# Performance work log

Measured on AMD Instinct MI355X. Metric: run time of the kernel, lower is better.

The kernel has to match this reference:

```python
import jax, jax.numpy as jnp
from jax import lax
import numpy as np

D_MODEL = 1024
BATCH = 2
SEQ = 8192
DEPTH = 1
DEC_BATCH = 128
DEC_SEQ = 8
PAST_LEN = 2048
PAGE_SIZE = 128

H_FOX = 8
DH_FOX = 64
FOX_BLOCK = 128
FOX_BIAS_CENTER = 2.0
H_GLA = 4
DK_GLA = 64
DV_GLA = 128
GLA_GATE_RANK = 16
GLA_TAU = 16.0
GLA_CHUNK = 64
N_MEM = 256
H_MEM = 4
DH_MEM = D_MODEL // H_MEM
N_KEYS = 128
N_EXPERTS = N_KEYS * N_KEYS
H_PEER = 8
D_KEY = 256
PEER_TOPK = 16
PEER_BLOCK = 256

EPS = 1e-6
NEG_INF = -1e30
FOX_W = H_FOX * DH_FOX
GLA_KW = H_GLA * DK_GLA
GLA_VW = H_GLA * DV_GLA
MIX_W = FOX_W + GLA_VW
IN_SIZES = (FOX_W, FOX_W, FOX_W, H_FOX, GLA_KW, GLA_KW, GLA_VW, GLA_GATE_RANK, GLA_VW)
D_IN = sum(IN_SIZES)


def rmsnorm(x, g):
    xf = x.astype(jnp.float32)
    y = xf * lax.rsqrt(jnp.mean(xf * xf, axis=-1, keepdims=True) + EPS)
    return (y * g.astype(jnp.float32)).astype(x.dtype)


def mixer_inputs(h, w_in, b_fox_f, w_gla_gate2, b_gla_gate):
    B, L, _ = h.shape
    splits = [int(s) for s in np.cumsum(IN_SIZES)[:-1]]
    fq, fk, fv, ff, gq, gk, gv, gg, gr = jnp.split(h @ w_in, splits, axis=-1)
    fq = fq.reshape(B, L, H_FOX, DH_FOX)
    fk = fk.reshape(B, L, H_FOX, DH_FOX)
    fv = fv.reshape(B, L, H_FOX, DH_FOX)
    logf = jax.nn.log_sigmoid((ff + b_fox_f).astype(jnp.float32))
    gq = gq.reshape(B, L, H_GLA, DK_GLA) * (DK_GLA ** -0.5)
    gk = gk.reshape(B, L, H_GLA, DK_GLA)
    gv = gv.reshape(B, L, H_GLA, DV_GLA)
    z = (gg @ w_gla_gate2 + b_gla_gate).astype(jnp.float32)
    log_a = (jax.nn.log_sigmoid(z) / GLA_TAU).reshape(B, L, H_GLA, DK_GLA)
    return fq, fk, fv, logf, gq, gk, gv, log_a, gr


def fox_prompt(q, k, v, logf):
    B, L, H, Dh = q.shape
    scale = Dh ** -0.5
    c_t = jnp.cumsum(logf, axis=1).transpose(0, 2, 1)
    nb = L // FOX_BLOCK
    qb = q.reshape(B, nb, FOX_BLOCK, H, Dh).transpose(1, 0, 2, 3, 4)
    cb = c_t.reshape(B, H, nb, FOX_BLOCK).transpose(2, 0, 1, 3)
    starts = jnp.arange(nb, dtype=jnp.int32) * FOX_BLOCK
    k_pos = jnp.arange(L, dtype=jnp.int32)

    def block(args):
        qi, ci, s0 = args
        s = jnp.einsum('bqhd,bkhd->bhqk', qi, k).astype(jnp.float32) * scale
        s = s + ci[..., :, None] - c_t[:, :, None, :]
        q_pos = s0 + jnp.arange(FOX_BLOCK, dtype=jnp.int32)
        s = jnp.where(k_pos[None, :] <= q_pos[:, None], s, NEG_INF)
        p = jax.nn.softmax(s, axis=-1).astype(v.dtype)
        return jnp.einsum('bhqk,bkhd->bqhd', p, v)

    o = lax.map(block, (qb, cb, starts))
    return o.transpose(1, 0, 2, 3, 4).reshape(B, L, H * Dh)


def fox_sample(q, k, v, logf, k_past, v_past, logf_past):
    B, L, H, Dh = q.shape
    P = k_past.shape[1]
    scale = Dh ** -0.5
    c_past = jnp.cumsum(logf_past.astype(jnp.float32), axis=1).transpose(0, 2, 1)
    c_new = c_past[:, :, -1:] + jnp.cumsum(logf, axis=1).transpose(0, 2, 1)
    s_past = jnp.einsum('bqhd,bkhd->bhqk', q, k_past).astype(jnp.float32) * scale
    s_past = s_past + c_new[..., :, None] - c_past[:, :, None, :]
    s_new = jnp.einsum('bqhd,bkhd->bhqk', q, k).astype(jnp.float32) * scale
    s_new = s_new + c_new[..., :, None] - c_new[:, :, None, :]
    s_new = jnp.where(jnp.tril(jnp.ones((L, L), dtype=bool)), s_new, NEG_INF)
    p = jax.nn.softmax(jnp.concatenate([s_past, s_new], axis=-1), axis=-1).astype(v.dtype)
    o = jnp.einsum('bhqk,bkhd->bqhd', p[..., :P], v_past) + jnp.einsum('bhqk,bkhd->bqhd', p[..., P:], v)
    return o.reshape(B, L, H * Dh)


def gla_chunk_size(L):
    return GLA_CHUNK if L % GLA_CHUNK == 0 else L


def gla_chunked(q, k, v, log_a, s0, chunk):
    B, L, H, dk = q.shape
    dv = v.shape[-1]
    n = L // chunk

    def blk(t):
        return t.astype(jnp.float32).reshape(B, n, chunk, H, t.shape[-1]).transpose(0, 3, 1, 2, 4)

    q, k, v, la = blk(q), blk(k), blk(v), blk(log_a)
    b = jnp.cumsum(la, axis=3)
    b_last = b[:, :, :, -1:, :]
    q_dec = q * jnp.exp(b)
    att = jnp.einsum('bhncd,bhnsd->bhncs', q_dec, k * jnp.exp(-b))
    att = jnp.where(jnp.tril(jnp.ones((chunk, chunk), dtype=bool)), att, 0.0)
    o_intra = jnp.einsum('bhncs,bhnse->bhnce', att, v)
    chunk_kv = jnp.einsum('bhnsd,bhnse->nbhde', k * jnp.exp(b_last - b), v)
    decay = jnp.exp(b_last[:, :, :, 0, :]).transpose(2, 0, 1, 3)

    def step(S, inp):
        dec, kv = inp
        return dec[..., None] * S + kv, S

    s_final, s_prev = lax.scan(step, s0.astype(jnp.float32), (decay, chunk_kv))
    o_inter = jnp.einsum('bhncd,nbhde->bhnce', q_dec, s_prev)
    o = (o_intra + o_inter).transpose(0, 2, 3, 1, 4).reshape(B, L, H, dv)
    return o, s_final


def mix_out(fox_o, gla_o, gr, g_gla_out, w_out):
    B, L = fox_o.shape[:2]
    gla_n = rmsnorm(gla_o, g_gla_out.reshape(H_GLA, DV_GLA)).reshape(B, L, GLA_VW)
    gla_n = gla_n * jax.nn.silu(gr.astype(jnp.float32))
    merged = jnp.concatenate([fox_o, gla_n.astype(fox_o.dtype)], axis=-1)
    return merged @ w_out


def memory_kv(mem, g_mem, w_mem_k, w_mem_v):
    B, M, _ = mem.shape
    m = rmsnorm(mem, g_mem)
    return (m @ w_mem_k).reshape(B, M, H_MEM, DH_MEM), (m @ w_mem_v).reshape(B, M, H_MEM, DH_MEM)


def cross_attn(h, mk, mv, w_q, w_o):
    B, L, _ = h.shape
    q = (h @ w_q).reshape(B, L, H_MEM, DH_MEM)
    s = jnp.einsum('blhd,bmhd->bhlm', q, mk).astype(jnp.float32) * (DH_MEM ** -0.5)
    p = jax.nn.softmax(s, axis=-1).astype(mv.dtype)
    o = jnp.einsum('bhlm,bmhd->blhd', p, mv).reshape(B, L, H_MEM * DH_MEM)
    return o @ w_o


def peer_ffn(h, w_q, subkeys, u, v):
    shp = h.shape
    hf = h.reshape(-1, shp[-1])
    T = hf.shape[0]
    pad = (-T) % PEER_BLOCK
    hp = jnp.pad(hf, ((0, pad), (0, 0))).reshape(-1, PEER_BLOCK, shp[-1])

    def block(hb):
        q = (hb @ w_q).reshape(PEER_BLOCK, H_PEER, 2, D_KEY // 2)
        s1 = jnp.einsum('thd,kd->thk', q[:, :, 0], subkeys[0]).astype(jnp.float32)
        s2 = jnp.einsum('thd,kd->thk', q[:, :, 1], subkeys[1]).astype(jnp.float32)
        v1, i1 = lax.top_k(s1, PEER_TOPK)
        v2, i2 = lax.top_k(s2, PEER_TOPK)
        cand = (v1[..., :, None] + v2[..., None, :]).reshape(PEER_BLOCK, H_PEER, PEER_TOPK * PEER_TOPK)
        sc, ci = lax.top_k(cand, PEER_TOPK)
        e = (jnp.take_along_axis(i1, ci // PEER_TOPK, axis=-1) * N_KEYS
             + jnp.take_along_axis(i2, ci % PEER_TOPK, axis=-1))
        g = jax.nn.softmax(sc, axis=-1)
        a = jax.nn.gelu(jnp.einsum('thkd,td->thk', u[e], hb).astype(jnp.float32))
        w = (g * a).astype(hb.dtype)
        return jnp.einsum('thk,thkd->td', w, v[e])

    out = lax.map(block, hp).reshape(-1, shp[-1])[:T]
    return out.reshape(shp)


def setup_inputs(seed: int = 0) -> dict:
    key = jax.random.key(seed)
    ks = iter(jax.random.split(key, 32))

    def nrm(shape, scale):
        return jax.random.normal(next(ks), shape, jnp.float32) * scale

    def gain(shape):
        return 1.0 + nrm(shape, 0.02)

    n_pages = PAST_LEN // PAGE_SIZE
    n_pool = (DEC_BATCH * n_pages * 5) // 4
    x_prompt = nrm((BATCH, SEQ, D_MODEL), 1.0)
    x_sample = nrm((DEC_BATCH, DEC_SEQ, D_MODEL), 1.0)
    cache_fox_k = nrm((DEPTH, n_pool, PAGE_SIZE, H_FOX, DH_FOX), 1.0)
    cache_fox_v = nrm((DEPTH, n_pool, PAGE_SIZE, H_FOX, DH_FOX), 1.0)
    cache_fox_logf = jax.nn.log_sigmoid(FOX_BIAS_CENTER + nrm((DEPTH, n_pool, PAGE_SIZE, H_FOX), 1.0))
    state_gla = nrm((DEPTH, DEC_BATCH, H_GLA, DK_GLA, DV_GLA), 1.0)
    cache_mem_k = nrm((DEPTH, DEC_BATCH, N_MEM, H_MEM, DH_MEM), 1.0)
    cache_mem_v = nrm((DEPTH, DEC_BATCH, N_MEM, H_MEM, DH_MEM), 1.0)
    page_table = jax.random.permutation(next(ks), n_pool)[:DEC_BATCH * n_pages]
    page_table = page_table.reshape(DEC_BATCH, n_pages).astype(jnp.int32)
    mem_prompt = nrm((BATCH, N_MEM, D_MODEL), 1.0)
    return {
        'x_prompt': x_prompt,
        'x_sample': x_sample,
        'cache_fox_k': cache_fox_k,
        'cache_fox_v': cache_fox_v,
        'cache_fox_logf': cache_fox_logf,
        'state_gla': state_gla,
        'cache_mem_k': cache_mem_k,
        'cache_mem_v': cache_mem_v,
        'page_table': page_table,
        'mem_prompt': mem_prompt,
        'g_mix': gain((DEPTH, D_MODEL)),
        'w_in': nrm((DEPTH, D_MODEL, D_IN), D_MODEL ** -0.5),
        'b_fox_f': FOX_BIAS_CENTER + nrm((DEPTH, H_FOX), 0.1),
        'w_gla_gate2': nrm((DEPTH, GLA_GATE_RANK, GLA_KW), GLA_GATE_RANK ** -0.5),
        'b_gla_gate': nrm((DEPTH, GLA_KW), 0.1),
        'g_gla_out': gain((DEPTH, GLA_VW)),
        'w_out': nrm((DEPTH, MIX_W, D_MODEL), MIX_W ** -0.5),
        'g_cross': gain((DEPTH, D_MODEL)),
        'g_mem': gain((DEPTH, D_MODEL)),
        'w_mem_k': nrm((DEPTH, D_MODEL, H_MEM * DH_MEM), D_MODEL ** -0.5),
        'w_mem_v': nrm((DEPTH, D_MODEL, H_MEM * DH_MEM), D_MODEL ** -0.5),
        'w_cross_q': nrm((DEPTH, D_MODEL, H_MEM * DH_MEM), D_MODEL ** -0.5),
        'w_cross_o': nrm((DEPTH, H_MEM * DH_MEM, D_MODEL), D_MODEL ** -0.5),
        'g_ffn': gain((DEPTH, D_MODEL)),
        'peer_w_q': nrm((DEPTH, D_MODEL, H_PEER * D_KEY), D_MODEL ** -0.5),
        'peer_subkeys': nrm((DEPTH, 2, N_KEYS, D_KEY // 2), (D_KEY // 2) ** -0.5),
        'peer_u': nrm((DEPTH, N_EXPERTS, D_MODEL), D_MODEL ** -0.5),
        'peer_v': nrm((DEPTH, N_EXPERTS, D_MODEL), D_MODEL ** -0.5),
        'g_final': gain((D_MODEL,)),
    }


def reference(x_prompt, x_sample, cache_fox_k, cache_fox_v, cache_fox_logf, state_gla,
              cache_mem_k, cache_mem_v, page_table, mem_prompt, g_mix, w_in, b_fox_f,
              w_gla_gate2, b_gla_gate, g_gla_out, w_out, g_cross, g_mem, w_mem_k, w_mem_v,
              w_cross_q, w_cross_o, g_ffn, peer_w_q, peer_subkeys, peer_u, peer_v, g_final):
    xp, xs = x_prompt, x_sample
    Bp, Lp = xp.shape[:2]
    Bs, Ls = xs.shape[:2]
    fk_p, fv_p, fl_p, gs_p, mk_p, mv_p = [], [], [], [], [], []
    fk_s, fv_s, fl_s, gs_s = [], [], [], []
# ... rest of the reference not shown
```

## Files before the change

kernel.hip:

```cpp
#define PH_MAX 13
#include <hip/hip_runtime.h>
#include <cstdio>
#include <cstdint>

namespace pg8 {
#define PG8_LAS __attribute__((address_space(3)))
typedef unsigned short bf16_t;
typedef short bf16x8 __attribute__((ext_vector_type(8)));
typedef float f32x4 __attribute__((ext_vector_type(4)));
typedef unsigned u32x4 __attribute__((ext_vector_type(4)));
typedef unsigned u32x2 __attribute__((ext_vector_type(2)));
constexpr int BM = 256, BK = 64, HALF = 128, HTB = HALF * BK * 2  , STAGE_BYTES = 8 * HTB, NXCD = 8, WGM = 8;

__host__ __device__ __forceinline__ int lds_byte(int r, int c) { const int st = (r >> 4) * 2 + (c >> 5), rr = r & 15, cc = c & 31, ob = rr * 64 + cc * 2; return st * 1024 + (ob ^ (((ob >> 9) & 1) << 5)); }
__host__ __device__ __forceinline__ void stage_rc(int b, int& R, int& C) { const int st = b / 1024, sb = b % 1024, swz = sb ^ (((sb >> 9) & 1) << 5); R = (st >> 1) * 16 + swz / 64; C = (st & 1) * 32 + (swz % 64) / 2; }

struct Unit { int pm, pn; };
struct Gemm { const bf16_t* A; const bf16_t* Bt; int lda, ldb, K; };

struct StaticOrder {
    int nM, nN, nwg, G, c;
    __host__ __device__ void init(int M, int N, int G_, int c_) { nM = M / BM; nN = N / BM; nwg = nM * nN; G = G_; c = c_; }
    __host__ __device__ bool next(int i, Unit& u) const {
        const long L = (long)i * G + c; if (L >= nwg) return false;
// ... 1019 lines not shown
#else
#pragma unroll 1
    for (int pp = 1; pp >= 0; --pp) { const int p = pp ? (NPAGES - 1 - F.wave) : F.wave;
        const int pg = __builtin_amdgcn_readfirstlane(pt[bs * NPAGES + p]);
        const float* Kb = (const float*)a.in[I_CFK] + ((size_t)pg * PAGE * 8 + h) * 64; const float* Vb = (const float*)a.in[I_CFV] + ((size_t)pg * PAGE * 8 + h) * 64;
        dec_page_fox(w, qa, Kb, Vb, (const float*)(ws + WS_SUF) + (size_t)(bs * 8 + h) * PASTL + p * PAGE, __builtin_bit_cast(float, __builtin_amdgcn_ds_bpermute(p << 2, __builtin_bit_cast(int, spx))), PL, ln); }
#endif
    dec_park<64>(w, CB + F.wave * WSTR, ln);
    __syncthreads();
    dec_combine<64>(F.wave * 64 + ln, CB, (bf16*)(ws + WS_MERGED) + (size_t)(TP + bs * LS) * DM + h * 64, DM);
    __syncthreads();
}
__device__ __forceinline__ void cross_sample_unit(const Frame& F, const Args& a, int u) {
    unsigned char* ws = a.ws; const int bs = u >> 2, h = u & 3;
    LAS float* PL = (LAS float*)F.lds + F.wave * DEC_PL; LAS float* CB = (LAS float*)F.lds + 8 * DEC_PL; constexpr int WSTR = 16 + 8 * 256;
    bf16x8 qa[8]; dec_load_q<256>(qa, (const bf16*)(ws + WS_QC) + (size_t)(TP + bs * LS) * DM + h * 256, DM, F.lane);
    DecW<256> w; dec_init(w);
    const float* Kb = (const float*)a.in[I_CMK] + ((size_t)(bs * 256 + F.wave * 32) * 4 + h) * 256; const float* Vb = (const float*)a.in[I_CMV] + ((size_t)(bs * 256 + F.wave * 32) * 4 + h) * 256;
#pragma unroll 1
    for (int c = 0; c < 2; ++c) dec_chunk<256, 1, 0>(w, qa, Kb + (size_t)c * 16 * 1024, Vb + (size_t)c * 16 * 1024, 1024, nullptr, 0.f, PL, F.lane);
    dec_park<256>(w, CB + F.wave * WSTR, F.lane);
    __syncthreads();
    dec_combine<256>(F.tid, CB, (bf16*)(ws + WS_OC) + (size_t)(TP + bs * LS) * DM + h * 256, DM);
    __syncthreads();
}


__device__ __forceinline__ void gla_g3_unit(const Frame& F, const Args& a, int u) {
    unsigned char* ws = a.ws;
    const int b = u >> 9, h = (u >> 7) & 3, n = u & 127; const int row0 = b * SEQ + n * 64;
    LAS float* QDT = (LAS float*)F.lds; LAS float* KIT = QDT + 4352; LAS float* LA = KIT + 4352; LAS float* ATT = LA; LAS float* VS = LA + 4352; LAS float* SP = VS + 8192;
#pragma unroll
    for (int i = 0; i < 16; ++i) { const int e = F.tid + NTHR * i; VS[e] = ((const float*)(ws + WS_GV))[(size_t)(row0 + (e >> 7)) * 512 + h * 128 + (e & 127)];
        SP[e] = ((const float*)(ws + WS_GKV))[((size_t)((b * 4 + h) * 128 + n) * 64) * 128 + e]; }
#pragma unroll
    for (int i = 0; i < 8; ++i) { const int e = F.tid + NTHR * i, t = e >> 6, dk = e & 63; const size_t gi = (size_t)(row0 + t) * 256 + h * 64 + dk;
        const float bb = ((const float*)(ws + WS_BB))[gi];
        QDT[dk * 68 + t] = ((const float*)(ws + WS_GQ))[gi] * __expf(bb); KIT[dk * 68 + t] = ((const float*)(ws + WS_GK))[gi] * __expf(-bb); }
    __syncthreads();
    {
        const int tp = F.tid & 31, sq = F.tid >> 5; float acc[2][4];
#pragma unroll
        for (int i = 0; i < 2; ++i)
#pragma unroll
            for (int j = 0; j < 4; ++j) acc[i][j] = 0.f;
        if (4 * sq <= 2 * tp + 1) {
#pragma unroll 8
            for (int dk = 0; dk < 64; ++dk) { const f32x2 q2 = *(const LAS f32x2*)(QDT + dk * 68 + 2 * tp); const f32x4 k4 = *(const LAS f32x4*)(KIT + dk * 68 + 4 * sq);
#pragma unroll
                for (int j = 0; j < 4; ++j) { acc[0][j] += q2.x * k4[j]; acc[1][j] += q2.y * k4[j]; } }
        }
#pragma unroll
        for (int j = 0; j < 4; ++j) { const int s = 4 * sq + j; f32x2 o; o.x = (s <= 2 * tp) ? acc[0][j] : 0.f; o.y = (s <= 2 * tp + 1) ? acc[1][j] : 0.f; *(LAS f32x2*)(ATT + s * 68 + 2 * tp) = o; }
    }
    __syncthreads();
    {
        const int dvq = F.tid & 31, tq = F.tid >> 5; float acc[4][4];
#pragma unroll
        for (int i = 0; i < 4; ++i)
#pragma unroll
            for (int j = 0; j < 4; ++j) acc[i][j] = 0.f;
#pragma unroll 8
        for (int s = 0; s < 64; ++s) { const f32x4 v4 = *(const LAS f32x4*)(VS + s * 128 + 4 * dvq), a4 = *(const LAS f32x4*)(ATT + s * 68 + 4 * tq);
#pragma unroll
            for (int i = 0; i < 4; ++i)
#pragma unroll
                for (int j = 0; j < 4; ++j) acc[i][j] += a4[i] * v4[j]; }
#pragma unroll 8
        for (int dk = 0; dk < 64; ++dk) { const f32x4 v4 = *(const LAS f32x4*)(SP + dk * 128 + 4 * dvq), a4 = *(const LAS f32x4*)(QDT + dk * 68 + 4 * tq);
#pragma unroll
            for (int i = 0; i < 4; ++i)
#pragma unroll
                for (int j = 0; j < 4; ++j) acc[i][j] += a4[i] * v4[j]; }
        __syncthreads();
#pragma unroll
        for (int i = 0; i < 4; ++i) *(LAS f32x4*)(VS + (4 * tq + i) * 128 + 4 * dvq) = (f32x4){acc[i][0], acc[i][1], acc[i][2], acc[i][3]};
    }
    __syncthreads();
#pragma unroll
    for (int rr = 0; rr < 8; ++rr) { const int t = F.wave * 8 + rr; const float v0 = VS[t * 128 + F.lane], v1 = VS[t * 128 + 64 + F.lane];
        const float r = rsqrtf(wave_sum(v0 * v0 + v1 * v1) * (1.f / 128.f) + EPS);
        const float* ggo = (const float*)a.in[I_GGO] + h * 128; const float* gr = (const float*)(ws + WS_GR) + (size_t)(row0 + t) * 512 + h * 128;
        bf16* mo = (bf16*)(ws + WS_MERGED) + (size_t)(row0 + t) * DM + 512 + h * 128;
        mo[F.lane] = (bf16)f2bf(v0 * r * ggo[F.lane] * silu(gr[F.lane])); mo[64 + F.lane] = (bf16)f2bf(v1 * r * ggo[64 + F.lane] * silu(gr[64 + F.lane])); }
    __syncthreads();
}

struct EpiSoftmaxP {
    static constexpr bool PERM = false, AFTER_DRAIN = true;
    const LAS unsigned long long* argp;
    __device__ __forceinline__ void fused(f32x4 (&acc)[2][2][4][2], const Unit&, int wr, int wc, int fr, int fq, PG8_LAS unsigned char* lds, int wid, int lane) const {
        LAS float* PM = (LAS float*)lds; LAS float* PS = PM + 1024;
        const int ub = (int)blockIdx.x; const int ldp = DM;
        bf16* P = (bf16*)((unsigned char*)ld_ptr(argp + N_INPUTS + 1) + WS_PC) + ((size_t)((ub >> 7) & 1) * SEQ + (ub & 31) * 256) * DM + ((ub >> 5) & 3) * 256;
        { int t2 = lane_id(); asm volatile("" : "+v"(t2)); fr = t2 & 15; fq = (t2 >> 4) & 3; }
#pragma unroll
        for (int ai = 0; ai < 2; ++ai)
#pragma unroll
            for (int m = 0; m < 4; ++m) { float mx = -INFINITY;
#pragma unroll
                for (int bj = 0; bj < 2; ++bj)
#pragma unroll
                    for (int n = 0; n < 2; ++n) { const f32x4 x = acc[ai][bj][m][n]; mx = fmaxf(mx, fmaxf(fmaxf(x[0], x[1]), fmaxf(x[2], x[3]))); }
                mx = fmaxf(mx, __shfl_xor(mx, 16)); mx = fmaxf(mx, __shfl_xor(mx, 32));
                if (fq == 0) PM[(ai * 128 + wr * 64 + m * 16 + fr) * 4 + wc] = mx; }
        asm volatile("s_waitcnt lgkmcnt(0)" ::: "memory"); __builtin_amdgcn_s_barrier(); asm volatile("" ::: "memory");
#pragma unroll
        for (int ai = 0; ai < 2; ++ai)
#pragma unroll
            for (int m = 0; m < 4; ++m) { const int r = ai * 128 + wr * 64 + m * 16 + fr; const f32x4 pm = *(const LAS f32x4*)(PM + r * 4);
                const float M = fmaxf(fmaxf(pm[0], pm[1]), fmaxf(pm[2], pm[3])); float s = 0.f;
#pragma unroll
                for (int bj = 0; bj < 2; ++bj)
#pragma unroll
                    for (int n = 0; n < 2; ++n) { f32x4 x = acc[ai][bj][m][n]; x[0] = fexp2(x[0] - M); x[1] = fexp2(x[1] - M); x[2] = fexp2(x[2] - M); x[3] = fexp2(x[3] - M); acc[ai][bj][m][n] = x; s += (x[0] + x[1]) + (x[2] + x[3]); }
                s += __shfl_xor(s, 16); s += __shfl_xor(s, 32);
                if (fq == 0) PS[r * 4 + wc] = s; }
        asm volatile("s_waitcnt lgkmcnt(0)" ::: "memory"); __builtin_amdgcn_s_barrier(); asm volatile("" ::: "memory");
#pragma unroll
        for (int ai = 0; ai < 2; ++ai)
#pragma unroll
            for (int m = 0; m < 4; ++m) { const int r = ai * 128 + wr * 64 + m * 16 + fr; const f32x4 ps = *(const LAS f32x4*)(PS + r * 4); const float inv = 1.f / ((ps[0] + ps[1]) + (ps[2] + ps[3]));
#pragma unroll
                for (int bj = 0; bj < 2; ++bj)
#pragma unroll
                    for (int n = 0; n < 2; ++n) { const f32x4 x = acc[ai][bj][m][n]; v2u o; o.x = pg8::cvt_pk_bf16(x[0] * inv, x[1] * inv); o.y = pg8::cvt_pk_bf16(x[2] * inv, x[3] * inv);
                        *(v2u*)(P + (size_t)r * ldp + bj * 128 + wc * 32 + n * 16 + fq * 4) = o; } }
        asm volatile("s_waitcnt lgkmcnt(0)" ::: "memory"); __builtin_amdgcn_s_barrier(); asm volatile("" ::: "memory");
    }
};

__device__ __forceinline__ void rms_rows_phase(const Frame& F, const float* X, const float* g, bf16* H) {
    const int gw = F.vcu * NWAVES + F.wave, NGW = F.G * NWAVES;
    for (int m = gw; m < TA; m += NGW) rms_row_bf16(X + (size_t)m * DM, g, H + (size_t)m * DM, F.lane);
}

__device__ __forceinline__ unsigned f2sort(float f) { const unsigned u = __builtin_bit_cast(unsigned, f); return u ^ ((u >> 31) ? 0xFFFFFFFFu : 0x80000000u); }
__device__ __forceinline__ float sort2f(unsigned s) { const unsigned u = s ^ ((s >> 31) ? 0x80000000u : 0xFFFFFFFFu); return __builtin_bit_cast(float, u); }
__device__ __forceinline__ float gelu_tanh(float x) { const float y = 0.7978845608028654f * (x + 0.044715f * x * x * x); const float e = __expf(2.f * y); return 0.5f * x * (1.f + (1.f - 2.f / (e + 1.f))); }
__device__ __forceinline__ unsigned gmax16(unsigned v) {
#pragma unroll
    for (int o = 1; o < 16; o <<= 1) { const unsigned t = (unsigned)__shfl_xor((int)v, o); v = v > t ? v : t; }
    return v;
}
typedef __bf16 bf16x2_t __attribute__((ext_vector_type(2)));
__device__ __forceinline__ float dot2bf(unsigned a, unsigned b, float c) {
#if __has_builtin(__builtin_amdgcn_fdot2_f32_bf16)
    return __builtin_amdgcn_fdot2_f32_bf16(__builtin_bit_cast(bf16x2_t, a), __builtin_bit_cast(bf16x2_t, b), c, false);
#else
    return c + bflo(a) * bflo(b) + bfhi(a) * bfhi(b);
#endif
}
template <bool SPLIT>
__device__ __forceinline__ void peer_token(const Frame& F, const Args& a, int row, LAS unsigned* TOPS, int ci0, int cj0, int ci1, int cj1, int ci2, int cj2, int ci3, int cj3, bool cv3, int half, LAS float* PART) {
    unsigned char* ws = a.ws; const int lane = F.lane, grp = lane >> 4, j16 = lane & 15;
    const bf16* sc = (const bf16*)(ws + WS_SC) + (size_t)row * 2048;
#pragma unroll 1
    for (int bt = 0; bt < 4; ++bt) {
        const v4u xq = *(const v4u*)(sc + (bt * 4 + grp) * 128 + 8 * j16);
        unsigned k[8]; const float xs[8] = {bflo(xq.x), bfhi(xq.x), bflo(xq.y), bfhi(xq.y), bflo(xq.z), bfhi(xq.z), bflo(xq.w), bfhi(xq.w)};
#pragma unroll
        for (int e = 0; e < 8; ++e) k[e] = (f2sort(xs[e]) & ~127u) | (unsigned)(127 - (8 * j16 + e));
        unsigned mine = 0u;
#pragma unroll 1
        for (int r = 0; r < 16; ++r) {
            unsigned m = k[0];
#pragma unroll
            for (int e = 1; e < 8; ++e) m = m > k[e] ? m : k[e];
            m = gmax16(m);
            if (j16 == r) mine = m;
#pragma unroll
            for (int e = 0; e < 8; ++e) k[e] = (k[e] == m) ? 0u : k[e];
        }
        TOPS[(bt * 4 + grp) * 16 + j16] = mine;
    }
    int ex[2]; float gx[2], sux[2];
#pragma unroll
    for (int ps = 0; ps < 2; ++ps) {
        const int hd = ps * 4 + grp; const LAS unsigned* T1 = TOPS + (2 * hd) * 16; const LAS unsigned* T2 = T1 + 16;
        unsigned k[4];
        { const float s0 = sort2f(T1[ci0] & ~127u) + sort2f(T2[cj0] & ~127u), s1 = sort2f(T1[ci1] & ~127u) + sort2f(T2[cj1] & ~127u),
                      s2 = sort2f(T1[ci2] & ~127u) + sort2f(T2[cj2] & ~127u), s3 = sort2f(T1[ci3] & ~127u) + sort2f(T2[cj3] & ~127u);
          k[0] = (f2sort(s0) & ~127u) | (unsigned)(127 - j16); k[1] = (f2sort(s1) & ~127u) | (unsigned)(127 - (j16 + 16)); k[2] = (f2sort(s2) & ~127u) | (unsigned)(127 - (j16 + 32));
          k[3] = cv3 ? ((f2sort(s3) & ~127u) | (unsigned)(127 - (j16 + 48))) : 0u; }
        unsigned mine = 0u;
#pragma unroll 1
        for (int r = 0; r < 16; ++r) {
            unsigned m = k[0] > k[1] ? k[0] : k[1]; const unsigned m2 = k[2] > k[3] ? k[2] : k[3]; m = m > m2 ? m : m2;
            m = gmax16(m);
            if (j16 == r) mine = m;
#pragma unroll
            for (int e = 0; e < 4; ++e) k[e] = (k[e] == m) ? 0u : k[e];
        }
        const int c = 127 - (int)(mine & 127u);
        int ci, cj;
        if (c < 16) { ci = 0; cj = c; } else if (c < 24) { ci = 1; cj = c - 16; } else if (c < 29) { ci = 2; cj = c - 24; } else if (c < 33) { ci = 3; cj = c - 29; }
        else if (c < 36) { ci = 4; cj = c - 33; } else if (c < 38) { ci = 5; cj = c - 36; } else if (c < 40) { ci = 6; cj = c - 38; } else if (c < 42) { ci = 7; cj = c - 40; } else { ci = c - 34; cj = 0; }
        const int i1 = 127 - (int)(T1[ci] & 127u), i2 = 127 - (int)(T2[cj] & 127u);
        ex[ps] = i1 * 128 + i2;
        const float sv = sort2f(mine & ~127u); const float s0 = __shfl(sv, lane & 48);
        float ee = __expf(sv - s0); float es = ee;
#pragma unroll
        for (int o = 1; o < 16; o <<= 1) es += __shfl_xor(es, o);
        const float* rsc = (const float*)(ws + WS_MISC);
        sux[ps] = rsc[ex[ps]]; gx[ps] = ee / es * rsc[16384 + ex[ps]];
    }
    {
        unsigned k0 = ((unsigned)ex[0] << 7) | (unsigned)lane, k1 = ((unsigned)ex[1] << 7) | (unsigned)(64 + lane);
#pragma unroll
        for (int k = 2; k <= 128; k <<= 1) {
#pragma unroll
            for (int j = k >> 1; j > 0; j >>= 1) {
                if (j == 64) { const unsigned lo = k0 < k1 ? k0 : k1, hi = k0 < k1 ? k1 : k0; k0 = lo; k1 = hi; }
                else {
                    const unsigned p0 = (unsigned)__shfl_xor((int)k0, j), p1 = (unsigned)__shfl_xor((int)k1, j);
                    const bool low = (lane & j) == 0; const bool asc0 = (lane & k) == 0, asc1 = ((64 + lane) & k) == 0;
                    const unsigned mn0 = k0 < p0 ? k0 : p0, mx0 = k0 < p0 ? p0 : k0, mn1 = k1 < p1 ? k1 : p1, mx1 = k1 < p1 ? p1 : k1;
                    k0 = (low == asc0) ? mn0 : mx0; k1 = (low == asc1) ? mn1 : mx1;
                }
            }
        }
        const int o0 = (int)(k0 & 127u), o1 = (int)(k1 & 127u);
        const float g0a = __shfl(gx[0], o0 & 63), g0b = __shfl(gx[1], o0 & 63), g1a = __shfl(gx[0], o1 & 63), g1b = __shfl(gx[1], o1 & 63);
        const float s0a = __shfl(sux[0], o0 & 63), s0b = __shfl(sux[1], o0 & 63), s1a = __shfl(sux[0], o1 & 63), s1b = __shfl(sux[1], o1 & 63);
        gx[0] = (o0 & 64) ? g0b : g0a; gx[1] = (o1 & 64) ? g1b : g1a; sux[0] = (o0 & 64) ? s0b : s0a; sux[1] = (o1 & 64) ? s1b : s1a;
        ex[0] = (int)(k0 >> 7); ex[1] = (int)(k1 >> 7);
    }
    const float rstd2 = rsqrtf(((const float*)(ws + WS_SS))[TA + row] * (1.f / 1024.f) + EPS);
    float hf[16];
    { const v4u* hp = (const v4u*)((const bf16*)(ws + WS_HB) + (size_t)row * DM + 16 * lane); const v4u h0 = hp[0], h1 = hp[1];
#pragma unroll
      for (int q = 0; q < 4; ++q) { hf[2 * q] = bflo(h0[q]); hf[2 * q + 1] = bfhi(h0[q]); hf[8 + 2 * q] = bflo(h1[q]); hf[8 + 2 * q + 1] = bfhi(h1[q]); } }
    float oacc[16];
#pragma unroll
    for (int i = 0; i < 16; ++i) oacc[i] = 0.f;
    const unsigned char* U = ws + WS_U16; const unsigned char* V = ws + WS_V16;
    v4u ub[8], vb[8];
    const int gbeg = SPLIT ? 8 * half : 0, gend = SPLIT ? 8 * half + 8 : 16;
    { const int ex0 = (gbeg < 8) ? ex[0] : ex[1];
#pragma unroll
      for (int i = 0; i < 8; ++i) { const int e = __builtin_amdgcn_readlane(ex0, i); ub[i] = *(const v4u*)(U + (size_t)e * DM + 16 * lane); } }
#pragma unroll 1
    for (int g8 = gbeg; g8 < gend; ++g8) {
        const int kb = g8 * 8; const int exs = (kb < 64) ? ex[0] : ex[1]; const float gxs = (kb < 64) ? gx[0] : gx[1]; const float sus = (kb < 64) ? sux[0] : sux[1];
#pragma unroll
        for (int i = 0; i < 8; ++i) { const int e = __builtin_amdgcn_readlane(exs, (kb & 63) + i); vb[i] = *(const v4u*)(V + (size_t)e * DM + 16 * lane); }
        float av[8];
#pragma unroll
        for (int i = 0; i < 8; ++i) { float s = 0.f;
#pragma unroll
            for (int q = 0; q < 4; ++q) { const f32x2 lo = __builtin_amdgcn_cvt_pk_f32_fp8((int)ub[i][q], false), hi = __builtin_amdgcn_cvt_pk_f32_fp8((int)ub[i][q], true);
                s += lo.x * hf[4 * q]; s += lo.y * hf[4 * q + 1]; s += hi.x * hf[4 * q + 2]; s += hi.y * hf[4 * q + 3]; }
            av[i] = s; }
        const bool b5 = lane & 32, b4 = lane & 16, b3 = lane & 8;
        float bq[4], cq[2], dq;
#pragma unroll
        for (int i = 0; i < 4; ++i) bq[i] = (b5 ? av[4 + i] : av[i]) + __shfl_xor(b5 ? av[i] : av[4 + i], 32);
#pragma unroll
        for (int i = 0; i < 2; ++i) cq[i] = (b4 ? bq[2 + i] : bq[i]) + __shfl_xor(b4 ? bq[i] : bq[2 + i], 16);
        dq = (b3 ? cq[1] : cq[0]) + __shfl_xor(b3 ? cq[0] : cq[1], 8);
        dq += __shfl_xor(dq, 4); dq += __shfl_xor(dq, 2); dq += __shfl_xor(dq, 1);
        const int src = (kb & 63) + (lane >> 3);
#if defined(PROBE_NOPEER)
        const float wmine = 0.f * __shfl(gxs, src) * gelu_tanh(dq * __shfl(sus, src));
#else
        const float wmine = __shfl(gxs, src) * gelu_tanh(dq * __shfl(sus, src) * rstd2);
#endif
        if (g8 + 1 < gend) { const int kn = kb + 8; const int exn = (kn < 64) ? ex[0] : ex[1];
#pragma unroll
            for (int i = 0; i < 8; ++i) { const int e = __builtin_amdgcn_readlane(exn, (kn & 63) + i); ub[i] = *(const v4u*)(U + (size_t)e * DM + 16 * lane); } }
#pragma unroll
        for (int i = 0; i < 8; ++i) { const float w = __builtin_bit_cast(float, __builtin_amdgcn_readlane(__builtin_bit_cast(int, wmine), 8 * i));
#pragma unroll
            for (int q = 0; q < 4; ++q) { const f32x2 lo = __builtin_amdgcn_cvt_pk_f32_fp8((int)vb[i][q], false), hi = __builtin_amdgcn_cvt_pk_f32_fp8((int)vb[i][q], true);
                oacc[4 * q] += w * lo.x; oacc[4 * q + 1] += w * lo.y; oacc[4 * q + 2] += w * hi.x; oacc[4 * q + 3] += w * hi.y; } }
    }
    if (SPLIT) {
        if (half == 1) {
#pragma unroll
            for (int q = 0; q < 4; ++q) *(LAS f32x4*)(PART + 16 * lane + 4 * q) = (f32x4){oacc[4 * q], oacc[4 * q + 1], oacc[4 * q + 2], oacc[4 * q + 3]}; }
        __syncthreads();
        if (half == 1) return;
#pragma unroll
        for (int q = 0; q < 4; ++q) { const f32x4 p = *(const LAS f32x4*)(PART + 16 * lane + 4 * q); oacc[4 * q] += p.x; oacc[4 * q + 1] += p.y; oacc[4 * q + 2] += p.z; oacc[4 * q + 3] += p.w; }
    }
    const f32x4* x2 = (const f32x4*)((const float*)(ws + WS_X2) + (size_t)row * DM + 16 * lane);
    f32x4 xv[4]; float ss = 0.f;
#pragma unroll
    for (int q = 0; q < 4; ++q) { xv[q] = x2[q]; xv[q].x += oacc[4 * q]; xv[q].y += oacc[4 * q + 1]; xv[q].z += oacc[4 * q + 2]; xv[q].w += oacc[4 * q + 3]; ss += (xv[q].x * xv[q].x + xv[q].y * xv[q].y) + (xv[q].z * xv[q].z + xv[q].w * xv[q].w); }
    const float r = rsqrtf(wave_sum(ss) * (1.f / DM) + EPS);
    const f32x4* gf = (const f32x4*)((const float*)a.in[I_GFIN] + 16 * lane);
    f32x4* y = (f32x4*)((row < TP ? a.out + O_YP + (size_t)row * DM : a.out + O_YS + (size_t)(row - TP) * DM) + 16 * lane);
#pragma unroll
    for (int q = 0; q < 4; ++q) { const f32x4 g4 = gf[q]; f32x4 o; o.x = xv[q].x * r * g4.x; o.y = xv[q].y * r * g4.y; o.z = xv[q].z * r * g4.z; o.w = xv[q].w * r * g4.w; y[q] = o; }
}
__device__ __forceinline__ void cand_ij(int c, int& ci, int& cj) {
    if (c < 16) { ci = 0; cj = c; } else if (c < 24) { ci = 1; cj = c - 16; } else if (c < 29) { ci = 2; cj = c - 24; } else if (c < 33) { ci = 3; cj = c - 29; }
    else if (c < 36) { ci = 4; cj = c - 33; } else if (c < 38) { ci = 5; cj = c - 36; } else if (c < 40) { ci = 6; cj = c - 38; } else if (c < 42) { ci = 7; cj = c - 40; } else if (c < 50) { ci = c - 34; cj = 0; } else { ci = 0; cj = 0; }
}
__device__ __forceinline__ void peer_phase(const Frame& F, const Args& a) {
    LAS unsigned* TOPS = (LAS unsigned*)F.lds + F.wave * 256;
    const int j16 = F.lane & 15; int ci0, cj0, ci1, cj1, ci2, cj2, ci3, cj3;
    cand_ij(j16, ci0, cj0); cand_ij(j16 + 16, ci1, cj1); cand_ij(j16 + 32, ci2, cj2); cand_ij(j16 + 48, ci3, cj3);
    const bool cv3 = (j16 + 48) < 50;
    const int gw = F.vcu * NWAVES + F.wave, NGW = F.G * NWAVES;
    const int nfull = TA / NGW, rem = TA - nfull * NGW;
#pragma unroll 1
    for (int i = 0; i < nfull; ++i) peer_token<false>(F, a, gw + i * NGW, TOPS, ci0, cj0, ci1, cj1, ci2, cj2, ci3, cj3, cv3, 0, nullptr);
    if (rem == 4 * F.G) {
        __syncthreads();
        peer_token<true>(F, a, nfull * NGW + F.vcu * 4 + (F.wave >> 1), TOPS, ci0, cj0, ci1, cj1, ci2, cj2, ci3, cj3, cv3, F.wave & 1, (LAS float*)F.lds + 8 * 256 + (F.wave >> 1) * 1024);
    } else {
        const int row = gw + nfull * NGW; if (row < TA) peer_token<false>(F, a, row, TOPS, ci0, cj0, ci1, cj1, ci2, cj2, ci3, cj3, cv3, 0, nullptr);
    }
}


template <class EpiS>
__device__ __forceinline__ void skinny_tile(const Frame& F, const bf16* A, int lda, const bf16* Bt, int ldb, int tm, int tn, const EpiS& E) {
    const int lane = F.lane, fr = lane & 15, fq = lane >> 4, w = F.wave;
    const bf16* ap = A + (size_t)(tm * 64 + fr) * lda + w * 128 + 8 * fq;
    const bf16* bp = Bt + (size_t)(tn * 64 + fr) * ldb + w * 128 + 8 * fq;
    v4u af[4][4], bfr[4][4];
#pragma unroll
    for (int m = 0; m < 4; ++m)
#pragma unroll
        for (int ks = 0; ks < 4; ++ks) { af[m][ks] = *(const v4u*)(ap + (size_t)(16 * m) * lda + ks * 32); bfr[m][ks] = *(const v4u*)(bp + (size_t)(16 * m) * ldb + ks * 32); }
    f32x4 acc[4][4];
#pragma unroll
    for (int m = 0; m < 4; ++m)
#pragma unroll
        for (int n = 0; n < 4; ++n) acc[m][n] = (f32x4){0.f, 0.f, 0.f, 0.f};
#pragma unroll
    for (int ks = 0; ks < 4; ++ks)
#pragma unroll
        for (int m = 0; m < 4; ++m)
#pragma unroll
            for (int n = 0; n < 4; ++n) acc[m][n] = __builtin_amdgcn_mfma_f32_16x16x32_bf16(__builtin_bit_cast(bf16x8, bfr[n][ks]), __builtin_bit_cast(bf16x8, af[m][ks]), acc[m][n], 0, 0, 0);
    LAS float* PS = (LAS float*)F.lds + w * 4096;
#pragma unroll
    for (int m = 0; m < 4; ++m)
#pragma unroll
        for (int n = 0; n < 4; ++n) *(LAS f32x4*)(PS + (16 * m + fr) * 64 + 16 * n + 4 * fq) = acc[m][n];
    __syncthreads();
    {
        const int row = F.tid >> 3, c8 = (F.tid & 7) * 8; const LAS float* P0 = (const LAS float*)F.lds + row * 64 + c8;
        f32x4 s0 = *(const LAS f32x4*)P0, s1 = *(const LAS f32x4*)(P0 + 4);
#pragma unroll
        for (int ww = 1; ww < 8; ++ww) { s0 += *(const LAS f32x4*)(P0 + ww * 4096); s1 += *(const LAS f32x4*)(P0 + ww * 4096 + 4); }
        float v[8] = {s0.x, s0.y, s0.z, s0.w, s1.x, s1.y, s1.z, s1.w};
        E(tm * 64 + row, tn * 64 + c8, v, F.tid);
    }
    __syncthreads();
}
struct EpiSk {
    float* d32; int ld32; bf16* d16; int ld16; float sc16;
    const float* res; int ldr;
    const float* gcol; float* ssq; const float* rsq;
    __device__ __forceinline__ void operator()(int row, int col, float (&v)[8], int tid) const {
        if (rsq) { const float rs = rsqrtf(rsq[row] * (1.f / 1024.f) + EPS);
#pragma unroll
            for (int i = 0; i < 8; ++i) v[i] *= rs; }
        if (res) { const f32x4 a = *(const f32x4*)(res + (size_t)row * ldr + col), b = *(const f32x4*)(res + (size_t)row * ldr + col + 4);
            v[0] += a.x; v[1] += a.y; v[2] += a.z; v[3] += a.w; v[4] += b.x; v[5] += b.y; v[6] += b.z; v[7] += b.w; }
        if (d32) { *(f32x4*)(d32 + (size_t)row * ld32 + col) = (f32x4){v[0], v[1], v[2], v[3]}; *(f32x4*)(d32 + (size_t)row * ld32 + col + 4) = (f32x4){v[4], v[5], v[6], v[7]}; }
        if (ssq) { float ss = 0.f;
#pragma unroll
            for (int i = 0; i < 8; ++i) ss += v[i] * v[i];
            ss += __shfl_xor(ss, 1); ss += __shfl_xor(ss, 2); ss += __shfl_xor(ss, 4);
            if ((tid & 7) == 0) atomicAdd(ssq + row, ss); }
        if (d16) { float w8[8];
#pragma unroll
            for (int i = 0; i < 8; ++i) w8[i] = v[i];
            if (gcol) { const f32x4 a = *(const f32x4*)(gcol + col), b = *(const f32x4*)(gcol + col + 4); w8[0] *= a.x; w8[1] *= a.y; w8[2] *= a.z; w8[3] *= a.w; w8[4] *= b.x; w8[5] *= b.y; w8[6] *= b.z; w8[7] *= b.w; }
            v4u o; o.x = pg8::cvt_pk_bf16(w8[0] * sc16, w8[1] * sc16); o.y = pg8::cvt_pk_bf16(w8[2] * sc16, w8[3] * sc16); o.z = pg8::cvt_pk_bf16(w8[4] * sc16, w8[5] * sc16); o.w = pg8::cvt_pk_bf16(w8[6] * sc16, w8[7] * sc16);
            *(v4u*)(d16 + (size_t)row * ld16 + col) = o; }
    }
};

#define SK_TM16(t) (4 * (((t) >> 5) >> 1) + (((t) & 31) >> 3))
#define SK_TN16(t) (8 * (((t) >> 5) & 1) + ((t) & 7))
#define SK_TM32(t) (4 * ((((t) & 255) >> 5) >> 1) + ((((t) & 31) + 32 * ((t) >> 8)) >> 4))
#define SK_TN32(t) (16 * ((((t) & 255) >> 5) & 1) + ((((t) & 31) + 32 * ((t) >> 8)) & 15))


#ifndef PH_MAX
#define PH_MAX 99
#endif
__global__ void __launch_bounds__(NTHR, 2) mega_fwd(Args args) {
    extern __shared__ __attribute__((aligned(16))) unsigned char lds_raw[];
    Frame F;
    F.lds = (LAS unsigned char*)lds_raw;
    F.wave = __builtin_amdgcn_readfirstlane((int)threadIdx.x >> 6); F.lane = lane_id(); F.tid = F.wave * 64 + F.lane;
    F.G = gridDim.x; { const int bx = blockIdx.x; F.vcu = (F.G % 8 == 0) ? (bx % 8) * (F.G / 8) + bx / 8 : bx; }
    volatile LAS unsigned* MISC = (volatile LAS unsigned*)(F.lds + MISC_OFF);
    LAS unsigned long long* ARGP = (LAS unsigned long long*)(F.lds + ARGS_OFF);
    for (int u = F.tid; u < (LDS_BYTES - LDSCTL_OFF) / 4; u += NTHR) ((LAS unsigned*)(F.lds + LDSCTL_OFF))[u] = 0u;
    __syncthreads();
    if (F.tid == 0) {
        ARGP[0] = (unsigned long long)args.in[0];
        ARGP[1] = (unsigned long long)args.in[1];
        ARGP[2] = (unsigned long long)args.in[2];
        ARGP[3] = (unsigned long long)args.in[3];
        ARGP[4] = (unsigned long long)args.in[4];
        ARGP[5] = (unsigned long long)args.in[5];
        ARGP[6] = (unsigned long long)args.in[6];
        ARGP[7] = (unsigned long long)args.in[7];
        ARGP[8] = (unsigned long long)args.in[8];
        ARGP[9] = (unsigned long long)args.in[9];
        ARGP[10] = (unsigned long long)args.in[10];
        ARGP[11] = (unsigned long long)args.in[11];
        ARGP[12] = (unsigned long long)args.in[12];
        ARGP[13] = (unsigned long long)args.in[13];
        ARGP[14] = (unsigned long long)args.in[14];
        ARGP[15] = (unsigned long long)args.in[15];
        ARGP[16] = (unsigned long long)args.in[16];
        ARGP[17] = (unsigned long long)args.in[17];
        ARGP[18] = (unsigned long long)args.in[18];
        ARGP[19] = (unsigned long long)args.in[19];
        ARGP[20] = (unsigned long long)args.in[20];
        ARGP[21] = (unsigned long long)args.in[21];
        ARGP[22] = (unsigned long long)args.in[22];
        ARGP[23] = (unsigned long long)args.in[23];
        ARGP[24] = (unsigned long long)args.in[24];
        ARGP[25] = (unsigned long long)args.in[25];
        ARGP[26] = (unsigned long long)args.in[26];
        ARGP[27] = (unsigned long long)args.in[27];
        ARGP[28] = (unsigned long long)args.in[28];
        ARGP[N_INPUTS] = (unsigned long long)args.out; ARGP[N_INPUTS + 1] = (unsigned long long)args.ws;
    }
    __syncthreads();
    { const XcdBarrier bar0 = xcd_barrier_post((unsigned*)((gu32*)(args.ws + WS_CTL) + CW_BAR), MISC + 8, F.wave); if (F.tid == 0) MISC[10] = bar0.x; }
    __syncthreads();
#define GRID_BAR() do { XcdBarrier bar_; bar_.bar = (unsigned*)((gu32*)((unsigned char*)ld_ptr(ARGP + N_INPUTS + 1) + WS_CTL) + CW_BAR); bar_.x = MISC[10]; bar_.st = MISC + 8; bar_.wave = F.wave; xcd_barrier(bar_); } while (0)
#define PHASE_ARGS const Args A = load_args(ARGP); unsigned char* const ws = A.ws; float* const out = A.out; (void)ws; (void)out; { int l_ = lane_id(); asm volatile("" : "+v"(l_)); F.lane = l_; F.tid = F.wave * 64 + l_; }

    { PHASE_ARGS;
    p0_prologue(F, A);
    }
    GRID_BAR();
#if defined(PROBE_BAR8)
    GRID_BAR(); GRID_BAR(); GRID_BAR(); GRID_BAR(); GRID_BAR(); GRID_BAR(); GRID_BAR(); GRID_BAR();
#endif
#if PH_MAX >= 1
    { PHASE_ARGS;
    {
        pg8::Gemm g{(const bf16*)(ws + WS_HB), (const bf16*)(ws + WS_WIN), DM, DM, DM};
        pg8::StaticOrder S; S.init(TA, N_IN, F.G, (int)blockIdx.x);
        EpiInProj E{out, ws, (const float*)A.in[I_BFF]};
        pg8::gemm_phase(F.lds, g, S, E, F.wave);
    }
    {
        const int off = (TA / 256) * (N_IN / 256) % F.G;
        pg8::Gemm g{(const bf16*)(ws + WS_MB), (const bf16*)(ws + WS_WMK), DM, DM, DM};
        pg8::StaticOrder S; S.init(512, DM, F.G, ((int)blockIdx.x + F.G - off) % F.G);
        EpiGen E{out + O_MKP, DM, (bf16*)(ws + WS_MK16), DM, 1.f, nullptr, nullptr, 0, 0, nullptr, nullptr, nullptr};
        pg8::gemm_phase(F.lds, g, S, E, F.wave);
    }
    {
        const int off = ((TA / 256) * (N_IN / 256) + 8) % F.G;
        pg8::Gemm g{(const bf16*)(ws + WS_MB), (const bf16*)(ws + WS_WMV), DM, DM, DM};
        pg8::StaticOrder S; S.init(512, DM, F.G, ((int)blockIdx.x + F.G - off) % F.G);
        EpiGen E{out + O_MVP, DM, nullptr, 0, 1.f, nullptr, nullptr, 0, 0, nullptr, nullptr, nullptr};
        pg8::gemm_phase(F.lds, g, S, E, F.wave);
    }
    {
        const int off = ((TA / 256) * (N_IN / 256) + 16) % F.G;
        pg8::Gemm g{(const bf16*)(ws + WS_WMV), (const bf16*)(ws + WS_MB), DM, DM, DM};
        pg8::StaticOrder S; S.init(DM, 512, F.G, ((int)blockIdx.x + F.G - off) % F.G);
        EpiGen E{nullptr, 0, (bf16*)(ws + WS_MVT16), 512, 1.f, nullptr, nullptr, 0, 0, nullptr, nullptr, nullptr};
        pg8::gemm_phase(F.lds, g, S, E, F.wave);
    }
    }
    GRID_BAR();
#endif
#if PH_MAX >= 2
    asm volatile("; ===PHASE 2===");
    { PHASE_ARGS;
    {
        const int gw = F.vcu * NWAVES + F.wave, NGW = F.G * NWAVES;
        for (int it = gw; it < 512; it += NGW) fox_norms_item(F, (const bf16*)(ws + WS_QF), (const bf16*)(ws + WS_KF), out + O_LFP, (float*)(ws + WS_MISC + MiB), (float*)(ws + WS_KBIAS), (float*)(ws + WS_MISC + MiB + 65536), it);
        for (int it = gw; it < NB_S * NPAGES; it += NGW) fox_suffix_item(F, (const float*)A.in[I_CFL], (const int*)A.in[I_PT], (float*)(ws + WS_SUF), (float*)(ws + WS_MISC + 2 * MiB), it);
        for (int u = F.vcu; u < 1024; u += F.G) gla_g1_unit(F, A, u);
        for (int u = F.vcu; u < 512; u += F.G) gla_sample_unit(F, A, u);
    }
    }
    GRID_BAR();
#endif
#if PH_MAX >= 3
    asm volatile("; ===PHASE 3===");
    { PHASE_ARGS;
    gla_scan(F, A);
    __syncthreads();
    for (int i = F.vcu; i < 256; i += F.G) { const int bh = i >> 4, s = i & 15;
        fox_attn_unit(F, (const bf16*)(ws + WS_QF), (const bf16*)(ws + WS_KF), (const bf16*)(ws + WS_VF), (const float*)(ws + WS_KBIAS), (const float*)(ws + WS_MISC + MiB + 65536), (const float*)(ws + WS_MISC + MiB), (bf16*)(ws + WS_MERGED), bh >> 3, bh & 7, s);
        fox_attn_unit(F, (const bf16*)(ws + WS_QF), (const bf16*)(ws + WS_KF), (const bf16*)(ws + WS_VF), (const float*)(ws + WS_KBIAS), (const float*)(ws + WS_MISC + MiB + 65536), (const float*)(ws + WS_MISC + MiB), (bf16*)(ws + WS_MERGED), bh >> 3, bh & 7, 31 - s); }
    }
    GRID_BAR();
#endif
#if PH_MAX >= 4
    asm volatile("; ===PHASE 4===");
    { PHASE_ARGS;
// ... 135 lines not shown
```

Measured before the change: 1.664 ms.

## Double-buffer PEER expert loads, move candidate table to LDS, swizzle skinny partials

The PEER token loop is unrolled by two with separate V buffers, so the U and V expert rows for the next group are loaded while the current group's dot products and accumulations run. The per-lane candidate index pairs move from registers into a small LDS table built once per block, which lowers register pressure. The skinny GEMM's cross-wave partial-sum buffer gets an XOR swizzle to cut LDS bank conflicts. The extra buffers raise VGPR use, which may lower occupancy, and the PROBE_NOPEER path is dropped.

Result: no change. 1.656 ms (-0.5%).

```diff
diff --git a/kernel.hip b/kernel.hip
--- a/kernel.hip
+++ b/kernel.hip
@@ -1195,8 +1195,8 @@
 #endif
 }
 template <bool SPLIT>
-__device__ __forceinline__ void peer_token(const Frame& F, const Args& a, int row, LAS unsigned* TOPS, int ci0, int cj0, int ci1, int cj1, int ci2, int cj2, int ci3, int cj3, bool cv3, int half, LAS float* PART) {
-    unsigned char* ws = a.ws; const int lane = F.lane, grp = lane >> 4, j16 = lane & 15;
+__device__ __forceinline__ void peer_token(const Frame& F, const Args& a, int row, LAS unsigned* TOPS, const LAS unsigned* CT, int half, LAS float* PART) {
+    unsigned char* ws = a.ws; const int lane = lane_id(), grp = lane >> 4, j16 = lane & 15;
     const bf16* sc = (const bf16*)(ws + WS_SC) + (size_t)row * 2048;
 #pragma unroll 1
     for (int bt = 0; bt < 4; ++bt) {
@@ -1221,6 +1221,8 @@
 #pragma unroll
     for (int ps = 0; ps < 2; ++ps) {
         const int hd = ps * 4 + grp; const LAS unsigned* T1 = TOPS + (2 * hd) * 16; const LAS unsigned* T2 = T1 + 16;
+        const unsigned c0_ = CT[j16], c1_ = CT[j16 + 16], c2_ = CT[j16 + 32], c3_ = CT[j16 + 48];
+        const int ci0 = c0_ & 255, cj0 = c0_ >> 8, ci1 = c1_ & 255, cj1 = c1_ >> 8, ci2 = c2_ & 255, cj2 = c2_ >> 8, ci3 = c3_ & 255, cj3 = c3_ >> 8; const bool cv3 = (j16 + 48) < 50;
         unsigned k[4];
         { const float s0 = sort2f(T1[ci0] & ~127u) + sort2f(T2[cj0] & ~127u), s1 = sort2f(T1[ci1] & ~127u) + sort2f(T2[cj1] & ~127u),
                       s2 = sort2f(T1[ci2] & ~127u) + sort2f(T2[cj2] & ~127u), s3 = sort2f(T1[ci3] & ~127u) + sort2f(T2[cj3] & ~127u);
@@ -1278,46 +1280,40 @@
 #pragma unroll
     for (int i = 0; i < 16; ++i) oacc[i] = 0.f;
     const unsigned char* U = ws + WS_U16; const unsigned char* V = ws + WS_V16;
-    v4u ub[8], vb[8];
+    v4u ub[8], vbA[8], vbB[8];
     const int gbeg = SPLIT ? 8 * half : 0, gend = SPLIT ? 8 * half + 8 : 16;
-    { const int ex0 = (gbeg < 8) ? ex[0] : ex[1];
-#pragma unroll
-      for (int i = 0; i < 8; ++i) { const int e = __builtin_amdgcn_readlane(ex0, i); ub[i] = *(const v4u*)(U + (size_t)e * DM + 16 * lane); } }
+#define PEER_LOAD(buf, TAB, g) do { const int kk_ = (g) * 8; const int exs_ = (kk_ < 64) ? ex[0] : ex[1]; \
+        _Pragma("unroll") for (int i = 0; i < 8; ++i) { const int e_ = __builtin_amdgcn_readlane(exs_, (kk_ & 63) + i); buf[i] = *(const v4u*)(TAB + (size_t)e_ * DM + 16 * lane); } } while (0)
+#define PEER_DOTS(buf, g, wout) do { const int kk_ = (g) * 8; const float gxs_ = (kk_ < 64) ? gx[0] : gx[1]; const float sus_ = (kk_ < 64) ? sux[0] : sux[1]; float av[8]; \
+        _Pragma("unroll") for (int i = 0; i < 8; ++i) { float s = 0.f; \
+            _Pragma("unroll") for (int q = 0; q < 4; ++q) { const f32x2 lo = __builtin_amdgcn_cvt_pk_f32_fp8((int)buf[i][q], false), hi = __builtin_amdgcn_cvt_pk_f32_fp8((int)buf[i][q], true); \
+                s += lo.x * hf[4 * q]; s += lo.y * hf[4 * q + 1]; s += hi.x * hf[4 * q + 2]; s += hi.y * hf[4 * q + 3]; } \
+            av[i] = s; } \
+        const bool b5 = lane & 32, b4 = lane & 16, b3_ = lane & 8; float bq[4], cq[2], dq; \
+        _Pragma("unroll") for (int i = 0; i < 4; ++i) bq[i] = (b5 ? av[4 + i] : av[i]) + __shfl_xor(b5 ? av[i] : av[4 + i], 32); \
+        _Pragma("unroll") for (int i = 0; i < 2; ++i) cq[i] = (b4 ? bq[2 + i] : bq[i]) + __shfl_xor(b4 ? bq[i] : bq[2 + i], 16); \
+        dq = (b3_ ? cq[1] : cq[0]) + __shfl_xor(b3_ ? cq[0] : cq[1], 8); \
+        dq += __shfl_xor(dq, 4); dq += __shfl_xor(dq, 2); dq += __shfl_xor(dq, 1); \
+        const int src = (kk_ & 63) + (lane >> 3); \
+        wout = __shfl(gxs_, src) * gelu_tanh(dq * __shfl(sus_, src) * rstd2); } while (0)
+#define PEER_ACC(buf, wv) do { _Pragma("unroll") for (int i = 0; i < 8; ++i) { const float w = __builtin_bit_cast(float, __builtin_amdgcn_readlane(__builtin_bit_cast(int, wv), 8 * i)); \
+        _Pragma("unroll") for (int q = 0; q < 4; ++q) { const f32x2 lo = __builtin_amdgcn_cvt_pk_f32_fp8((int)buf[i][q], false), hi = __builtin_amdgcn_cvt_pk_f32_fp8((int)buf[i][q], true); \
+            oacc[4 * q] += w * lo.x; oacc[4 * q + 1] += w * lo.y; oacc[4 * q + 2] += w * hi.x; oacc[4 * q + 3] += w * hi.y; } } } while (0)
+    PEER_LOAD(ub, U, gbeg); PEER_LOAD(vbA, V, gbeg);
 #pragma unroll 1
-    for (int g8 = gbeg; g8 < gend; ++g8) {
-        const int kb = g8 * 8; const int exs = (kb < 64) ? ex[0] : ex[1]; const float gxs = (kb < 64) ? gx[0] : gx[1]; const float sus = (kb < 64) ? sux[0] : sux[1];
-#pragma unroll
-        for (int i = 0; i < 8; ++i) { const int e = __builtin_amdgcn_readlane(exs, (kb & 63) + i); vb[i] = *(const v4u*)(V + (size_t)e * DM + 16 * lane); }
-        float av[8];
-#pragma unroll
-        for (int i = 0; i < 8; ++i) { float s = 0.f;
-#pragma unroll
-            for (int q = 0; q < 4; ++q) { const f32x2 lo = __builtin_amdgcn_cvt_pk_f32_fp8((int)ub[i][q], false), hi = __builtin_amdgcn_cvt_pk_f32_fp8((int)ub[i][q], true);
-                s += lo.x * hf[4 * q]; s += lo.y * hf[4 * q + 1]; s += hi.x * hf[4 * q + 2]; s += hi.y * hf[4 * q + 3]; }
-            av[i] = s; }
-        const bool b5 = lane & 32, b4 = lane & 16, b3 = lane & 8;
-        float bq[4], cq[2], dq;
-#pragma unroll
-        for (int i = 0; i < 4; ++i) bq[i] = (b5 ? av[4 + i] : av[i]) + __shfl_xor(b5 ? av[i] : av[4 + i], 32);
-#pragma unroll
-        for (int i = 0; i < 2; ++i) cq[i] = (b4 ? bq[2 + i] : bq[i]) + __shfl_xor(b4 ? bq[i] : bq[2 + i], 16);
-        dq = (b3 ? cq[1] : cq[0]) + __shfl_xor(b3 ? cq[0] : cq[1], 8);
-        dq += __shfl_xor(dq, 4); dq += __shfl_xor(dq, 2); dq += __shfl_xor(dq, 1);
-        const int src = (kb & 63) + (lane >> 3);
-#if defined(PROBE_NOPEER)
-        const float wmine = 0.f * __shfl(gxs, src) * gelu_tanh(dq * __shfl(sus, src));
-#else
-        const float wmine = __shfl(gxs, src) * gelu_tanh(dq * __shfl(sus, src) * rstd2);
-#endif
-        if (g8 + 1 < gend) { const int kn = kb + 8; const int exn = (kn < 64) ? ex[0] : ex[1];
-#pragma unroll
-            for (int i = 0; i < 8; ++i) { const int e = __builtin_amdgcn_readlane(exn, (kn & 63) + i); ub[i] = *(const v4u*)(U + (size_t)e * DM + 16 * lane); } }
-#pragma unroll
-        for (int i = 0; i < 8; ++i) { const float w = __builtin_bit_cast(float, __builtin_amdgcn_readlane(__builtin_bit_cast(int, wmine), 8 * i));
-#pragma unroll
-            for (int q = 0; q < 4; ++q) { const f32x2 lo = __builtin_amdgcn_cvt_pk_f32_fp8((int)vb[i][q], false), hi = __builtin_amdgcn_cvt_pk_f32_fp8((int)vb[i][q], true);
-                oacc[4 * q] += w * lo.x; oacc[4 * q + 1] += w * lo.y; oacc[4 * q + 2] += w * hi.x; oacc[4 * q + 3] += w * hi.y; } }
-    }
+    for (int g0 = gbeg; g0 < gend; g0 += 2) {
+        float w0, w1;
+        PEER_DOTS(ub, g0, w0);
+        PEER_LOAD(ub, U, g0 + 1); PEER_LOAD(vbB, V, g0 + 1);
+        PEER_ACC(vbA, w0);
+        PEER_DOTS(ub, g0 + 1, w1);
+        { const int gn = (g0 + 2 < gend) ? g0 + 2 : g0 + 1;
+          PEER_LOAD(ub, U, gn); PEER_LOAD(vbA, V, gn); }
+        PEER_ACC(vbB, w1);
+    }
+#undef PEER_LOAD
+#undef PEER_DOTS
+#undef PEER_ACC
     if (SPLIT) {
         if (half == 1) {
 #pragma unroll
@@ -1327,13 +1323,14 @@
 #pragma unroll
         for (int q = 0; q < 4; ++q) { const f32x4 p = *(const LAS f32x4*)(PART + 16 * lane + 4 * q); oacc[4 * q] += p.x; oacc[4 * q + 1] += p.y; oacc[4 * q + 2] += p.z; oacc[4 * q + 3] += p.w; }
     }
-    const f32x4* x2 = (const f32x4*)((const float*)(ws + WS_X2) + (size_t)row * DM + 16 * lane);
+    asm volatile("" : "+s"(row)); const int lane2 = lane_id();
+    const f32x4* x2 = (const f32x4*)((const float*)(ws + WS_X2) + (size_t)row * DM + 16 * lane2);
     f32x4 xv[4]; float ss = 0.f;
 #pragma unroll
     for (int q = 0; q < 4; ++q) { xv[q] = x2[q]; xv[q].x += oacc[4 * q]; xv[q].y += oacc[4 * q + 1]; xv[q].z += oacc[4 * q + 2]; xv[q].w += oacc[4 * q + 3]; ss += (xv[q].x * xv[q].x + xv[q].y * xv[q].y) + (xv[q].z * xv[q].z + xv[q].w * xv[q].w); }
     const float r = rsqrtf(wave_sum(ss) * (1.f / DM) + EPS);
-    const f32x4* gf = (const f32x4*)((const float*)a.in[I_GFIN] + 16 * lane);
-    f32x4* y = (f32x4*)((row < TP ? a.out + O_YP + (size_t)row * DM : a.out + O_YS + (size_t)(row - TP) * DM) + 16 * lane);
+    const f32x4* gf = (const f32x4*)((const float*)a.in[I_GFIN] + 16 * lane2);
+    f32x4* y = (f32x4*)((row < TP ? a.out + O_YP + (size_t)row * DM : a.out + O_YS + (size_t)(row - TP) * DM) + 16 * lane2);
 #pragma unroll
     for (int q = 0; q < 4; ++q) { const f32x4 g4 = gf[q]; f32x4 o; o.x = xv[q].x * r * g4.x; o.y = xv[q].y * r * g4.y; o.z = xv[q].z * r * g4.z; o.w = xv[q].w * r * g4.w; y[q] = o; }
 }
@@ -1343,18 +1340,18 @@
 }
 __device__ __forceinline__ void peer_phase(const Frame& F, const Args& a) {
     LAS unsigned* TOPS = (LAS unsigned*)F.lds + F.wave * 256;
-    const int j16 = F.lane & 15; int ci0, cj0, ci1, cj1, ci2, cj2, ci3, cj3;
-    cand_ij(j16, ci0, cj0); cand_ij(j16 + 16, ci1, cj1); cand_ij(j16 + 32, ci2, cj2); cand_ij(j16 + 48, ci3, cj3);
-    const bool cv3 = (j16 + 48) < 50;
+    LAS unsigned* CT = (LAS unsigned*)F.lds + 8 * 256 + 4 * 1024;
+    if (F.tid < 64) { int ci, cj; cand_ij(F.tid, ci, cj); CT[F.tid] = (unsigned)ci | ((unsigned)cj << 8); }
+    __syncthreads();
     const int gw = F.vcu * NWAVES + F.wave, NGW = F.G * NWAVES;
     const int nfull = TA / NGW, rem = TA - nfull * NGW;
 #pragma unroll 1
-    for (int i = 0; i < nfull; ++i) peer_token<false>(F, a, gw + i * NGW, TOPS, ci0, cj0, ci1, cj1, ci2, cj2, ci3, cj3, cv3, 0, nullptr);
+    for (int i = 0; i < nfull; ++i) peer_token<false>(F, a, gw + i * NGW, TOPS, CT, 0, nullptr);
     if (rem == 4 * F.G) {
         __syncthreads();
-        peer_token<true>(F, a, nfull * NGW + F.vcu * 4 + (F.wave >> 1), TOPS, ci0, cj0, ci1, cj1, ci2, cj2, ci3, cj3, cv3, F.wave & 1, (LAS float*)F.lds + 8 * 256 + (F.wave >> 1) * 1024);
+        peer_token<true>(F, a, nfull * NGW + F.vcu * 4 + (F.wave >> 1), TOPS, CT, F.wave & 1, (LAS float*)F.lds + 8 * 256 + (F.wave >> 1) * 1024);
     } else {
-        const int row = gw + nfull * NGW; if (row < TA) peer_token<false>(F, a, row, TOPS, ci0, cj0, ci1, cj1, ci2, cj2, ci3, cj3, cv3, 0, nullptr);
+        const int row = gw + nfull * NGW; if (row < TA) peer_token<false>(F, a, row, TOPS, CT, 0, nullptr);
     }
 }
 
@@ -1384,13 +1381,14 @@
 #pragma unroll
     for (int m = 0; m < 4; ++m)
 #pragma unroll
-        for (int n = 0; n < 4; ++n) *(LAS f32x4*)(PS + (16 * m + fr) * 64 + 16 * n + 4 * fq) = acc[m][n];
-    __syncthreads();
-    {
-        const int row = F.tid >> 3, c8 = (F.tid & 7) * 8; const LAS float* P0 = (const LAS float*)F.lds + row * 64 + c8;
-        f32x4 s0 = *(const LAS f32x4*)P0, s1 = *(const LAS f32x4*)(P0 + 4);
-#pragma unroll
-        for (int ww = 1; ww < 8; ++ww) { s0 += *(const LAS f32x4*)(P0 + ww * 4096); s1 += *(const LAS f32x4*)(P0 + ww * 4096 + 4); }
+        for (int n = 0; n < 4; ++n) *(LAS f32x4*)(PS + (16 * m + fr) * 64 + 4 * ((4 * n + fq) ^ fr)) = acc[m][n];
+    __syncthreads();
+    {
+        const int row = F.tid >> 3, c8 = (F.tid & 7) * 8; const LAS float* PR = (const LAS float*)F.lds + row * 64;
+        const int ch0 = 4 * (((F.tid & 7) * 2) ^ (row & 15)), ch1 = 4 * (((F.tid & 7) * 2 + 1) ^ (row & 15));
+        f32x4 s0 = *(const LAS f32x4*)(PR + ch0), s1 = *(const LAS f32x4*)(PR + ch1);
+#pragma unroll
+        for (int ww = 1; ww < 8; ++ww) { s0 += *(const LAS f32x4*)(PR + ww * 4096 + ch0); s1 += *(const LAS f32x4*)(PR + ww * 4096 + ch1); }
         float v[8] = {s0.x, s0.y, s0.z, s0.w, s1.x, s1.y, s1.z, s1.w};
         E(tm * 64 + row, tn * 64 + c8, v, F.tid);
     }
```
